# Kernel tuning notes

Measured on AMD Instinct MI355X. Metric: run time of the kernel, lower is better.

Reference implementation:

```python
"""Hybrid bidirectional encoder trunk: 4 layers of parallel head groups (Hymba-style).

Each layer is one gated mixer sub-layer over the residual stream:
  h = RMSNorm(x)
  [f_in | q | k | v | gate] = h @ W_in        (one combined input projection)
  Fourier group : Re(DFT2 over (positions, group channels)) per channel group -> per-group linear map
  Diff-attn group: two softmax maps per head, (A1 - lambda*A2) @ V, QK-norm + partial rotary, sub-RMSNorm
  y = concat([fourier_out, attn_out]) * silu(gate)
  x = x + y @ W_out
16 learned meta tokens are prepended before layer 0 and dropped at the end.

Inputs:
  x            (BATCH, SEQ, D_MODEL)
  meta_tokens  (N_META, D_MODEL)
  norm_gain    (DEPTH, D_MODEL)
  w_in         (DEPTH, D_MODEL, IN_WIDTH)
  w_fourier    (DEPTH, N_FOURIER_GROUPS, FOURIER_GROUP_DIM, FOURIER_GROUP_DIM)
  q_norm_gain, k_norm_gain, lambda_q1, lambda_k1, lambda_q2, lambda_k2  (DEPTH, HEAD_DIM)
  subln_gain   (DEPTH, V_HEAD_DIM)
  w_out        (DEPTH, MIX_WIDTH, D_MODEL)
Output: (BATCH, SEQ, D_MODEL)
"""
import math
import jax, jax.numpy as jnp
from jax import lax

D_MODEL = 1024
BATCH = 8
SEQ = 4096
DEPTH = 4

MIX_WIDTH = D_MODEL
FOURIER_WIDTH = MIX_WIDTH // 2
ATTN_WIDTH = MIX_WIDTH - FOURIER_WIDTH
N_FOURIER_GROUPS = 4
FOURIER_GROUP_DIM = FOURIER_WIDTH // N_FOURIER_GROUPS
N_ATTN_HEADS = 4
HEAD_DIM = ATTN_WIDTH // (2 * N_ATTN_HEADS)
V_HEAD_DIM = 2 * HEAD_DIM
QK_WIDTH = N_ATTN_HEADS * 2 * HEAD_DIM
V_WIDTH = N_ATTN_HEADS * V_HEAD_DIM
IN_WIDTH = FOURIER_WIDTH + 2 * QK_WIDTH + V_WIDTH + MIX_WIDTH
ROT_DIM = HEAD_DIM // 4
ROPE_THETA = 500000.0
N_META = 16
Q_BLOCK = 128
NORM_EPS = 1e-6


def rms_norm(x, g, eps=NORM_EPS):
    xf = x.astype(jnp.float32)
    y = xf * lax.rsqrt(jnp.mean(xf * xf, axis=-1, keepdims=True) + eps)
    return y.astype(x.dtype) * g


def rope_tables(length):
    inv_freq = ROPE_THETA ** (-jnp.arange(0, ROT_DIM, 2, dtype=jnp.float32) / ROT_DIM)
    pos = jnp.arange(length, dtype=jnp.float32)
    ang = pos[:, None] * inv_freq[None, :]
    return jnp.cos(ang), jnp.sin(ang)


def apply_partial_rotary(x, cos, sin):
    xr = x[..., :ROT_DIM].astype(jnp.float32)
    half = ROT_DIM // 2
    x1, x2 = xr[..., :half], xr[..., half:]
    c = cos[None, :, None, None, :]
    s = sin[None, :, None, None, :]
    rot = jnp.concatenate([x1 * c - x2 * s, x2 * c + x1 * s], axis=-1)
    return jnp.concatenate([rot.astype(x.dtype), x[..., ROT_DIM:]], axis=-1)


def fourier_mixer(f_in, w_f):
    b, l, _ = f_in.shape
    u = f_in.reshape(b, l, N_FOURIER_GROUPS, FOURIER_GROUP_DIM).astype(jnp.float32)
    f = jnp.fft.fft2(u, axes=(1, 3), norm="ortho").real.astype(f_in.dtype)
    out = jnp.einsum('blgc,gce->blge', f, w_f)
    return out.reshape(b, l, FOURIER_WIDTH)


def diff_attention(q, k, v, lam):
    b, l = q.shape[0], q.shape[1]
    seq = l - N_META
    scale = HEAD_DIM ** -0.5
    vf = v.astype(jnp.float32)
    lam_f = lam.astype(jnp.float32)

    def attend(qb):
        s = jnp.einsum('bqhcd,bkhcd->bhcqk', qb, k).astype(jnp.float32) * scale
        p = jax.nn.softmax(s, axis=-1)
        a = p[:, :, 0] - lam_f * p[:, :, 1]
        o = jnp.einsum('bhqk,bkhd->bqhd', a, vf)
        return o.astype(v.dtype)

    o_meta = attend(q[:, :N_META])
    nb = seq // Q_BLOCK
    q_real = q[:, N_META:].reshape(b, nb, Q_BLOCK, N_ATTN_HEADS, 2, HEAD_DIM)
    o_real = lax.map(attend, jnp.moveaxis(q_real, 1, 0))
    o_real = jnp.moveaxis(o_real, 0, 1).reshape(b, seq, N_ATTN_HEADS, V_HEAD_DIM)
    return jnp.concatenate([o_meta, o_real], axis=1)


def setup_inputs(seed: int = 0) -> dict:
    key = jax.random.key(seed)
    ks = jax.random.split(key, 16)
    f32 = jnp.float32
    x = jax.random.normal(ks[0], (BATCH, SEQ, D_MODEL), f32)
    meta_tokens = jax.random.normal(ks[1], (N_META, D_MODEL), f32)
    norm_gain = 1.0 + 0.02 * jax.random.normal(ks[2], (DEPTH, D_MODEL), f32)
    w_in = jax.random.normal(ks[3], (DEPTH, D_MODEL, IN_WIDTH), f32) * D_MODEL ** -0.5
    w_fourier = jax.random.normal(ks[4], (DEPTH, N_FOURIER_GROUPS, FOURIER_GROUP_DIM, FOURIER_GROUP_DIM), f32) * FOURIER_GROUP_DIM ** -0.5
    q_norm_gain = 1.0 + 0.02 * jax.random.normal(ks[5], (DEPTH, HEAD_DIM), f32)
    k_norm_gain = 1.0 + 0.02 * jax.random.normal(ks[6], (DEPTH, HEAD_DIM), f32)
    lambda_q1 = 0.1 * jax.random.normal(ks[7], (DEPTH, HEAD_DIM), f32)
    lambda_k1 = 0.1 * jax.random.normal(ks[8], (DEPTH, HEAD_DIM), f32)
    lambda_q2 = 0.1 * jax.random.normal(ks[9], (DEPTH, HEAD_DIM), f32)
    lambda_k2 = 0.1 * jax.random.normal(ks[10], (DEPTH, HEAD_DIM), f32)
    subln_gain = 1.0 + 0.02 * jax.random.normal(ks[11], (DEPTH, V_HEAD_DIM), f32)
    w_out = jax.random.normal(ks[12], (DEPTH, MIX_WIDTH, D_MODEL), f32) * MIX_WIDTH ** -0.5
    return {"x": x, "meta_tokens": meta_tokens, "norm_gain": norm_gain, "w_in": w_in,
            "w_fourier": w_fourier, "q_norm_gain": q_norm_gain, "k_norm_gain": k_norm_gain,
            "lambda_q1": lambda_q1, "lambda_k1": lambda_k1, "lambda_q2": lambda_q2,
            "lambda_k2": lambda_k2, "subln_gain": subln_gain, "w_out": w_out}


def reference(x, meta_tokens, norm_gain, w_in, w_fourier, q_norm_gain, k_norm_gain,
              lambda_q1, lambda_k1, lambda_q2, lambda_k2, subln_gain, w_out):
    b = x.shape[0]
    meta = jnp.broadcast_to(meta_tokens[None].astype(x.dtype), (b, N_META, D_MODEL))
    h_res = jnp.concatenate([meta, x], axis=1)
    l = h_res.shape[1]
    cos, sin = rope_tables(l)
    splits = [FOURIER_WIDTH, FOURIER_WIDTH + QK_WIDTH, FOURIER_WIDTH + 2 * QK_WIDTH,
              FOURIER_WIDTH + 2 * QK_WIDTH + V_WIDTH]

    for li in range(DEPTH):
        lambda_init = 0.8 - 0.6 * math.exp(-0.3 * li)
        h = rms_norm(h_res, norm_gain[li])
        proj = h @ w_in[li]
        f_in, q, k, v, gate = jnp.split(proj, splits, axis=-1)

        f_out = fourier_mixer(f_in, w_fourier[li])

        q = q.reshape(b, l, N_ATTN_HEADS, 2, HEAD_DIM)
        k = k.reshape(b, l, N_ATTN_HEADS, 2, HEAD_DIM)
        v = v.reshape(b, l, N_ATTN_HEADS, V_HEAD_DIM)
        q = apply_partial_rotary(rms_norm(q, q_norm_gain[li]), cos, sin)
        k = apply_partial_rotary(rms_norm(k, k_norm_gain[li]), cos, sin)
        lam = (jnp.exp(jnp.sum(lambda_q1[li].astype(jnp.float32) * lambda_k1[li].astype(jnp.float32)))
               - jnp.exp(jnp.sum(lambda_q2[li].astype(jnp.float32) * lambda_k2[li].astype(jnp.float32)))
               + lambda_init)
        o = diff_attention(q, k, v, lam)
        o = rms_norm(o, subln_gain[li]) * (1.0 - lambda_init)
        a_out = o.reshape(b, l, V_WIDTH)

        y = jnp.concatenate([f_out, a_out], axis=-1) * jax.nn.silu(gate)
        h_res = h_res + y @ w_out[li]

    return h_res[:, N_META:]
```

## Files before the change

### kernel.hip

```cpp
#include <hip/hip_runtime.h>
#include <hip/hip_bf16.h>
#include <hip/hip_cooperative_groups.h>
#include <cstdio>
#include <cstdint>
namespace cg = cooperative_groups;

#ifndef MULTI_LAUNCH
#define MULTI_LAUNCH 0
#endif

typedef unsigned short u16;
using bf16x8 = __attribute__((ext_vector_type(8))) short;
using s16x4  = __attribute__((ext_vector_type(4))) short;
using f32x4  = __attribute__((ext_vector_type(4))) float;
using f32x16 = __attribute__((ext_vector_type(16))) float;
using u32x4  = __attribute__((ext_vector_type(4))) unsigned;
using u32x2  = __attribute__((ext_vector_type(2))) unsigned;

constexpr int NB = 8, SEQ = 4096, NMETA = 16, L = 4112, DM = 1024, DEPTH = 4;
constexpr int R = NB * L;
constexpr int RP = 33024;
constexpr int INW = 3072;
constexpr int NH = 4;
constexpr int LP = 4224;
// ... 423 lines not shown
      const float* rope = (const float*)(ws + OFF_ROPE);
      u16* dbase = (u16*)(ws + (isq ? OFF_QN : OFF_KN));
#pragma unroll
      for (int ai = 0; ai < 2; ++ai)
#pragma unroll
        for (int m = 0; m < 4; ++m) {
          const int row = rbase + ai * 128 + m * 16;
          const bool valid = row < R;
          const int rowc = valid ? row : 0;
          int b, l; row_bl(rowc, valid ? b0 : 0, b, l);
          const float sc = scv[ai][m];
          f32x4 v00 = acc[ai][0][m][0] * sc, v01 = acc[ai][0][m][1] * sc, v10 = acc[ai][1][m][0] * sc, v11 = acc[ai][1][m][1] * sc;
          float ss = 0.f;
#pragma unroll
          for (int j = 0; j < 4; ++j) ss += v00[j] * v00[j] + v01[j] * v01[j] + v10[j] * v10[j] + v11[j] * v11[j];
          ss += __shfl_xor(ss, 16); ss += __shfl_xor(ss, 32);
          const float rq = rsqrtf(ss * (1.0f / 64.f) + EPS) * qsc;
          v00 = v00 * g00 * rq; v01 = v01 * g01 * rq; v10 = v10 * g10 * rq; v11 = v11 * g11 * rq;
          const f32x4 c0 = *(const f32x4*)(rope + l * 16), c1 = *(const f32x4*)(rope + l * 16 + 4), s0 = *(const f32x4*)(rope + l * 16 + 8), s1 = *(const f32x4*)(rope + l * 16 + 12);
          f32x4 p0, p1;
#pragma unroll
          for (int j = 0; j < 4; ++j) { p0[j] = __shfl_xor(v00[j], 16); p1[j] = __shfl_xor(v01[j], 16); }
          if (fq == 0) { v00 = v00 * c0 - p0 * s0; v01 = v01 * c1 - p1 * s1; }
          else if (fq == 1) { v00 = v00 * c0 + p0 * s0; v01 = v01 * c1 + p1 * s1; }
          if (valid) {
            u16* dst = dbase + (((size_t)(b * NH + h)) * LP + l) * 128 + comp * 64 + 8 * fq;
            u32x4 w0 = {cvtpk(v00[0], v00[1]), cvtpk(v00[2], v00[3]), cvtpk(v01[0], v01[1]), cvtpk(v01[2], v01[3])};
            u32x4 w1 = {cvtpk(v10[0], v10[1]), cvtpk(v10[2], v10[3]), cvtpk(v11[0], v11[1]), cvtpk(v11[2], v11[3])};
            *(u32x4*)(dst) = w0; *(u32x4*)(dst + 32) = w1;
          }
          CBAR();
        }
    } else if (nt < 8) {
      const int cv = (nt - 6) * 256 + wc * 64;
      const int h = cv >> 7, dv = (cv & 127) + 8 * fq;
      u16* vt = (u16*)(ws + OFF_VN);
#pragma unroll
      for (int ai = 0; ai < 2; ++ai)
#pragma unroll
        for (int m = 0; m < 4; ++m) {
          const int row = rbase + ai * 128 + m * 16;
          if (row < R) {
            int b, l; row_bl(row, b0, b, l);
            const float sc = scv[ai][m];
            const int o = l & 15;
            const int pos = (l & ~15) + 8 * ((o >> 2) & 1) + 4 * (o >> 3) + (o & 3);
            u16* dst = vt + ((size_t)(b * NH + h) * 128 + dv) * LP + pos;
#pragma unroll
            for (int bj = 0; bj < 2; ++bj)
#pragma unroll
              for (int n = 0; n < 2; ++n)
#pragma unroll
                for (int j = 0; j < 4; ++j) dst[(size_t)(bj * 32 + n * 4 + j) * LP] = f2bf(acc[ai][bj][m][n][j] * sc);
          }
          CBAR();
        }
    } else {
      u16* gg = (u16*)(ws + OFF_GG);
      const int cgc = (nt - 8) * 256 + wc * 64 + 8 * fq;
#pragma unroll
      for (int ai = 0; ai < 2; ++ai)
#pragma unroll
        for (int m = 0; m < 4; ++m) {
          const int row = rbase + ai * 128 + m * 16;
          if (row < R) {
            const float sc = scv[ai][m];
            u16* dst = gg + (size_t)row * DM + cgc;
#pragma unroll
            for (int bj = 0; bj < 2; ++bj) {
              f32x4 a = acc[ai][bj][m][0] * sc, c = acc[ai][bj][m][1] * sc;
#pragma unroll
              for (int j = 0; j < 4; ++j) { a[j] = a[j] * __builtin_amdgcn_rcpf(1.0f + __expf(-a[j])); c[j] = c[j] * __builtin_amdgcn_rcpf(1.0f + __expf(-c[j])); }
              u32x4 w = {cvtpk(a[0], a[1]), cvtpk(a[2], a[3]), cvtpk(c[0], c[1]), cvtpk(c[2], c[3])};
              *(u32x4*)(dst + bj * 32) = w;
            }
          }
          CBAR();
        }
    }
  }
};
DI void phaseA(const P2& p, int li, char* smem, int mode, int pn, unsigned* sig) {
  pg8::Gemm g; g.A = (const u16*)(p.ws + OFF_XB); g.Bt = (const u16*)(p.ws + OFF_WIN) + (size_t)li * INW * DM; g.M = RP; g.N = INW; g.K = DM;
  pg8::Order S; S.mode = mode; S.st.init(RP - 256, INW, gridDim.x, blockIdx.x); S.pm = RP / 256 - 1; S.pn = pn; S.sig = sig; S.bready = nullptr;
  EpiA E; E.ws = p.ws; E.li = li;
  pg8::gemm_phase((PG8_LAS unsigned char*)smem, g, S, E);
}

struct EpiC {
  char* ws; float* out; const float* x; const float* meta; int li;
  DI void operator()(const f32x4 (&acc)[2][2][4][2], const pg8::Unit& u, int wr, int wc, int fr, int fq) const {
    const int mt = u.pm, nt = u.pn;
    const bool last = (li == DEPTH - 1), first = (li == 0);
    u16* xb = (u16*)(ws + OFF_XB);
    float* rsp = (float*)(ws + OFF_RSS);
    const int b0 = (mt * 256) / L;
    const int rbase = mt * 256 + wr * 64 + fr;
    const int cb = nt * 256 + wc * 32 + 8 * fq;
#pragma unroll
    for (int ai = 0; ai < 2; ++ai)
#pragma unroll
      for (int m = 0; m < 4; ++m) {
        const int row = rbase + ai * 128 + m * 16;
        const bool valid = row < R;
        float ss = 0.f;
        if (valid) {
          int b, l; row_bl(row, b0, b, l);
          u16* xr = xb + (size_t)row * DM + cb;
          const float* xin = (l < NMETA ? meta + (size_t)l * DM : x + ((size_t)b * SEQ + (l - NMETA)) * DM) + cb;
          float* orow = out + ((size_t)b * SEQ + (l - NMETA)) * DM + cb;
#pragma unroll
          for (int bj = 0; bj < 2; ++bj) {
            f32x4 a, c;
            if (first) { a = *(const f32x4*)(xin + bj * 128); c = *(const f32x4*)(xin + bj * 128 + 4); }
            else { const u32x4 w = *(const u32x4*)(xr + bj * 128);
              a = f32x4{__uint_as_float(w[0] << 16), __uint_as_float(w[0] & 0xffff0000u), __uint_as_float(w[1] << 16), __uint_as_float(w[1] & 0xffff0000u)};
              c = f32x4{__uint_as_float(w[2] << 16), __uint_as_float(w[2] & 0xffff0000u), __uint_as_float(w[3] << 16), __uint_as_float(w[3] & 0xffff0000u)}; }
            a += acc[ai][bj][m][0]; c += acc[ai][bj][m][1];
            if (last) { if (l >= NMETA) { *(f32x4*)(orow + bj * 128) = a; *(f32x4*)(orow + bj * 128 + 4) = c; } }
            else { u32x4 w = {cvtpk(a[0], a[1]), cvtpk(a[2], a[3]), cvtpk(c[0], c[1]), cvtpk(c[2], c[3])}; *(u32x4*)(xr + bj * 128) = w; }
#pragma unroll
            for (int j = 0; j < 4; ++j) ss += a[j] * a[j] + c[j] * c[j];
          }
        }
        ss += __shfl_xor(ss, 16); ss += __shfl_xor(ss, 32);
        if (valid && !last && fq == 0) rsp[(size_t)row * 16 + nt * 4 + wc] = ss;
        if (m == 1 || m == 3) CBAR();
      }
  }
};
DI void phaseC(const P2& p, int li, char* smem, int mode, int pn, unsigned* sig) {
  pg8::Gemm g; g.A = (const u16*)(p.ws + OFF_GY); g.Bt = (const u16*)(p.ws + OFF_WOUT) + (size_t)li * DM * DM; g.M = RP; g.N = DM; g.K = DM;
  pg8::Order S; S.mode = mode; S.st.init(li == DEPTH - 1 ? RP : RP - 256, DM, gridDim.x, blockIdx.x); S.pm = RP / 256 - 1; S.pn = pn; S.sig = sig;
  S.bready = nullptr;
  EpiC E; E.ws = p.ws; E.out = p.out; E.x = p.x; E.meta = p.meta; E.li = li;
  pg8::gemm_phase((PG8_LAS unsigned char*)smem, g, S, E);
}

#define KSWZ(row, colB) ((row) * 256 + ((colB) ^ (((row) & 15) << 4)))
DI int v_st(int k, int c) { const int kk = (k & ~0xC) | ((k & 4) << 1) | ((k & 8) >> 1); return ((kk >> 3) * 4 + (c >> 5)) * 512 + ((kk & 7) * 32 + (c & 31)) * 2; }
DI int v_rd_base(int lane) { return ((lane & 3) << 3) | (((lane >> 2) & 3) << 6) | (((lane >> 4) & 1) << 5) | (((lane >> 5) & 1) << 8); }
constexpr int v_rd_off(int d0, int ks, int half) { return d0 * 512 + ks * 4096 + half * 2048; }
template <int OFF> DI s16x4 tr_read(int vb) {
  s16x4 r; asm volatile("ds_read_b64_tr_b16 %0, %1 offset:%2" : "=&v"(r) : "v"(vb), "i"(OFF) : "memory"); return r;
}
template <int D0> DI void pv_one(f32x16& od, int vb, bf16x8 pa0, bf16x8 pa1, bf16x8 pa2, bf16x8 pa3) {
  const s16x4 l0 = tr_read<v_rd_off(D0, 0, 0)>(vb), h0 = tr_read<v_rd_off(D0, 0, 1)>(vb), l1 = tr_read<v_rd_off(D0, 1, 0)>(vb), h1 = tr_read<v_rd_off(D0, 1, 1)>(vb);
  const s16x4 l2 = tr_read<v_rd_off(D0, 2, 0)>(vb), h2 = tr_read<v_rd_off(D0, 2, 1)>(vb), l3 = tr_read<v_rd_off(D0, 3, 0)>(vb), h3 = tr_read<v_rd_off(D0, 3, 1)>(vb);
  asm volatile("s_waitcnt lgkmcnt(0)" ::: "memory"); __builtin_amdgcn_sched_barrier(0);
#define PKV(Lo, Hi) (bf16x8){Lo[0], Lo[1], Lo[2], Lo[3], Hi[0], Hi[1], Hi[2], Hi[3]}
  od = MFMA32(pa0, PKV(l0, h0), od);
  od = MFMA32(pa1, PKV(l1, h1), od);
  od = MFMA32(pa2, PKV(l2, h2), od);
  od = MFMA32(pa3, PKV(l3, h3), od);
#undef PKV
}

DI void attn_tile(const P2& p, int li, int item, char* smem) {
  const int tid = opaque_tid(), wid = tid >> 6, lane = tid & 63, r32 = lane & 31, hi = lane >> 5;
  const int cm = wid >> 2, rg = wid & 3;
  const int bh = item / 33, qb = item - bh * 33;
  const int b = bh >> 2, h = bh & 3;
  const u16* Qh = (const u16*)(p.ws + OFF_QN) + (size_t)bh * LP * 128;
  const u16* Kh = (const u16*)(p.ws + OFF_KN) + (size_t)bh * LP * 128;
  const u16* Vh = (const u16*)(p.ws + OFF_VN) + (size_t)bh * 128 * LP;
  const float* cst = (const float*)(p.ws + OFF_CST) + li * 8;
  const float lam = cst[0], oml = cst[1];
  const int lq = qb * 128 + rg * 32 + r32;
  bf16x8 qr[4];
#pragma unroll
  for (int d0 = 0; d0 < 4; ++d0) qr[d0] = *(const bf16x8*)(Qh + (size_t)lq * 128 + cm * 64 + d0 * 16 + hi * 8);
  const int sr = tid >> 4, sc = (tid & 15) * 8;
  const int kst0 = KSWZ(sr, sc * 2), kst1 = KSWZ(32 + sr, sc * 2);
  const int vrow = tid >> 3, vch = tid & 7;
  const int vst0 = 16384 + vrow * 128 + ((vch ^ ((vrow >> 1) & 7)) << 4), vst1 = vst0 + 64 * 128;
  int voff[4];
#pragma unroll
  for (int ks = 0; ks < 4; ++ks) voff[ks] = 16384 + r32 * 128 + (((2 * ks + hi) ^ ((r32 >> 1) & 7)) << 4);
  int koff[4];
#pragma unroll
  for (int d0 = 0; d0 < 4; ++d0) koff[d0] = r32 * 256 + ((cm * 128 + d0 * 32 + hi * 16) ^ ((r32 & 15) << 4));
  f32x16 o[4];
#pragma unroll
  for (int d = 0; d < 4; ++d)
#pragma unroll
    for (int r = 0; r < 16; ++r) o[d][r] = 0.f;
  float lsum = 0.f;
  u32x4 gk0, gk1, gv0, gv1;
  f32x16 pA0, pA1, pB0, pB1;
  bf16x8 pa0, pa1, pa2, pa3;
#define SBAR() __builtin_amdgcn_sched_barrier(0)
  const u16* kp_ = Kh + (size_t)sr * 128 + sc; const u16* vp_ = Vh + (size_t)vrow * LP + vch * 8;
#define LOADT(jt) do { gk0 = *(const u32x4*)(kp_); gk1 = *(const u32x4*)(kp_ + 32 * 128); \
    gv0 = *(const u32x4*)(vp_); gv1 = *(const u32x4*)(vp_ + (size_t)64 * LP); kp_ += 64 * 128; vp_ += 64; } while (0)
#define WRITET(ro) do { *(u32x4*)(smem + (ro) + kst0) = gk0; *(u32x4*)(smem + (ro) + kst1) = gk1; \
    *(u32x4*)(smem + (ro) + vst0) = gv0; *(u32x4*)(smem + (ro) + vst1) = gv1; } while (0)
#define QKMM(P0, P1, kb_) do { _Pragma("unroll") for (int d0 = 0; d0 < 4; ++d0) { \
      const bf16x8 b0_ = *(const bf16x8*)((kb_) + koff[d0]); const bf16x8 b1_ = *(const bf16x8*)((kb_) + koff[d0] + 8192); \
      P0 = MFMA32(b0_, qr[d0], P0); P1 = MFMA32(b1_, qr[d0], P1); } } while (0)
  \
  \
#define QKT(P0, P1, ro, MASKED) do { const char* kb_ = smem + (ro); \
    _Pragma("unroll") for (int r = 0; r < 16; ++r) { P0[r] = 0.f; P1[r] = 0.f; } \
    QKMM(P0, P1, kb_); \
    if (MASKED) { _Pragma("unroll") for (int r = 8; r < 16; ++r) P0[r] = -1e30f; _Pragma("unroll") for (int r = 0; r < 16; ++r) P1[r] = -1e30f; } } while (0)
#define EXPS(P0, P1) do { _Pragma("unroll") for (int r = 0; r < 16; ++r) { P0[r] = __builtin_amdgcn_exp2f(P0[r]); P1[r] = __builtin_amdgcn_exp2f(P1[r]); } } while (0)
#define EXPH(P, B0_) do { _Pragma("unroll") for (int r = 0; r < 8; ++r) P[(B0_) + r] = __builtin_amdgcn_exp2f(P[(B0_) + r]); } while (0)
#define PK4(P, BASE, OUT) do { u32x4 w = {cvtpk(P[BASE + 0], P[BASE + 1]), cvtpk(P[BASE + 2], P[BASE + 3]), cvtpk(P[BASE + 4], P[BASE + 5]), cvtpk(P[BASE + 6], P[BASE + 7])}; \
    OUT = *reinterpret_cast<bf16x8*>(&w); } while (0)
#define PACK(P0, P1) do { float s0_ = P0[0], s1_ = P0[1], s2_ = P0[2], s3_ = P0[3]; \
    _Pragma("unroll") for (int r = 4; r < 16; r += 4) { s0_ = addf(s0_, P0[r]); s1_ = addf(s1_, P0[r + 1]); s2_ = addf(s2_, P0[r + 2]); s3_ = addf(s3_, P0[r + 3]); } \
    _Pragma("unroll") for (int r = 0; r < 16; r += 4) { s0_ = addf(s0_, P1[r]); s1_ = addf(s1_, P1[r + 1]); s2_ = addf(s2_, P1[r + 2]); s3_ = addf(s3_, P1[r + 3]); } \
    lsum += (s0_ + s1_) + (s2_ + s3_); \
    PK4(P0, 0, pa0); PK4(P0, 8, pa1); PK4(P1, 0, pa2); PK4(P1, 8, pa3); } while (0)
#define PVD(D0, vb) do { const bf16x8 v0_ = *(const bf16x8*)((vb) + voff[0] + (D0) * 4096), v1_ = *(const bf16x8*)((vb) + voff[1] + (D0) * 4096); \
    const bf16x8 v2_ = *(const bf16x8*)((vb) + voff[2] + (D0) * 4096), v3_ = *(const bf16x8*)((vb) + voff[3] + (D0) * 4096); \
    o[D0] = MFMA32(pa0, v0_, o[D0]); o[D0] = MFMA32(pa1, v1_, o[D0]); o[D0] = MFMA32(pa2, v2_, o[D0]); o[D0] = MFMA32(pa3, v3_, o[D0]); } while (0)
#define STEP(C0, C1, N0, N1, jj, NX, MASKED) do { const int j_ = (jj); \
    if (j_ + 2 < NKT) WRITET(r2); \
    if (j_ + 3 < NKT) LOADT(j_ + 3); \
    SBAR(); \
    if (act) { if (NX) QKT(N0, N1, r1, MASKED); \
    PACK(C0, C1); } \
    SBAR(); \
    if (act) { const char* vb_ = smem + r0; \
      PVD(0, vb_); if (NX) EXPH(N0, 0); \
      PVD(1, vb_); if (NX) EXPH(N0, 8); \
      PVD(2, vb_); if (NX) EXPH(N1, 0); \
      PVD(3, vb_); if (NX) EXPH(N1, 8); } \
    SBAR(); \
    __syncthreads(); \
    { const int t_ = r0; r0 = r1; r1 = r2; r2 = t_; } } while (0)
  int r0 = 0, r1 = 32768, r2 = 65536;
  LOADT(0); WRITET(0); LOADT(1); WRITET(32768); LOADT(2);
  __syncthreads();
  const bool act = (qb < 32) || (rg == 0);
  QKT(pA0, pA1, 0, 0); EXPS(pA0, pA1);
  for (int j = 0; j < NKT - 3; j += 2) {
    STEP(pA0, pA1, pB0, pB1, j, 1, 0);
    STEP(pB0, pB1, pA0, pA1, j + 1, 1, 0);
  }
  STEP(pA0, pA1, pB0, pB1, NKT - 3, 1, 0);
  STEP(pB0, pB1, pA0, pA1, NKT - 2, 1, 1);
  STEP(pA0, pA1, pB0, pB1, NKT - 1, 0, 0);
#undef STEP
#undef PVD
#undef PACK
#undef PK4
#undef EXPS
#undef EXPH
#undef QKT
#undef QKMM
#undef LOADT
#undef WRITET
  lsum += __shfl_xor(lsum, 32);
  float inv = 1.0f / lsum; if (cm == 1) inv *= lam;
  float* li_l = (float*)(smem + 98304) + wid * 32;
  if (hi == 0) li_l[r32] = inv;
  __syncthreads();
  float rl[16];
#pragma unroll
  for (int r = 0; r < 16; ++r) rl[r] = li_l[crow(r, hi)];
#pragma unroll
  for (int d = 0; d < 4; ++d)
#pragma unroll
    for (int r = 0; r < 16; ++r) o[d][r] *= rl[r];
  float* xbuf = (float*)smem + rg * 4096;
  if (cm == 1) {
#pragma unroll
    for (int d = 0; d < 4; ++d)
#pragma unroll
      for (int r = 0; r < 16; ++r) xbuf[crow(r, hi) * 128 + d * 32 + r32] = o[d][r];
  }
  __syncthreads();
  if (cm == 0) {
    u16* gy = (u16*)(p.ws + OFF_GY); const u16* gg = (const u16*)(p.ws + OFF_GG);
    const float* sg = (const float*)(p.ws + OFF_SMALL) + 512 + li * 128;
    const float s0 = sg[r32], s1 = sg[32 + r32], s2 = sg[64 + r32], s3 = sg[96 + r32];
#pragma unroll
    for (int r = 0; r < 16; ++r) {
      const int rr = crow(r, hi);
      const float v0 = o[0][r] - xbuf[rr * 128 + r32], v1 = o[1][r] - xbuf[rr * 128 + 32 + r32];
      const float v2 = o[2][r] - xbuf[rr * 128 + 64 + r32], v3 = o[3][r] - xbuf[rr * 128 + 96 + r32];
      float ss = v0 * v0 + v1 * v1 + v2 * v2 + v3 * v3;
      ss += __shfl_xor(ss, 1); ss += __shfl_xor(ss, 2); ss += __shfl_xor(ss, 4); ss += __shfl_xor(ss, 8); ss += __shfl_xor(ss, 16);
      const float rinv = rsqrtf(ss * (1.0f / 128.f) + EPS) * oml;
      const int l = qb * 128 + rg * 32 + rr;
      if (l < L) {
        const size_t go = ((size_t)(b * L + l)) * DM + 512 + h * 128 + r32;
        u16* g = gy + go; const u16* gi = gg + go;
        g[0]  = f2bf(v0 * rinv * s0 * bf2f(gi[0]));
        g[32] = f2bf(v1 * rinv * s1 * bf2f(gi[32]));
        g[64] = f2bf(v2 * rinv * s2 * bf2f(gi[64]));
        g[96] = f2bf(v3 * rinv * s3 * bf2f(gi[96]));
      }
    }
  }
  __syncthreads();
}

DI void fourier_tile(const P2& p, int li, int item, char* smem) {
  const int tid = opaque_tid(), wid = tid >> 6, lane = tid & 63, fr = lane & 15, fq = lane >> 4;
  const int qd = wid >> 2, wq = wid & 3;
  const int b = item / 68, rem = item - b * 68, g = rem / 17, kt = rem - g * 17;
  const u16* Cm = (const u16*)(p.ws + OFF_CM); const u16* Sm = (const u16*)(p.ws + OFF_SM);
  const u16* uta = (const u16*)(p.ws + OFF_UTA); const u16* utb = (const u16*)(p.ws + OFF_UTB);
  char* As = smem; char* Bs = smem + 65536;
  const int srow = tid >> 3, scc = tid & 7;
  const int soff = srow * 128 + ((scc ^ ((srow >> 1) & 7)) << 4);
  const u16* cgp = Cm + (size_t)(kt * 128 + srow) * KP + scc * 8;
  const u16* sgp = Sm + (size_t)(kt * 128 + srow) * KP + scc * 8;
  const u16* uap = uta + ((size_t)(b * 512 + g * 128 + srow)) * KP + scc * 8;
  const u16* ubp = utb + ((size_t)(b * 512 + g * 128 + srow)) * KP + scc * 8;
  u32x4 raA[4], ruaA[2], rubA[2], raB[4], ruaB[2], rubB[2];
#define FLOAD(ra, rua, rub, k2) do { ra[0] = *(const u32x4*)(cgp + (k2) * 64); ra[1] = *(const u32x4*)(cgp + (size_t)64 * KP + (k2) * 64); \
    ra[2] = *(const u32x4*)(sgp + (k2) * 64); ra[3] = *(const u32x4*)(sgp + (size_t)64 * KP + (k2) * 64); \
    rua[0] = *(const u32x4*)(uap + (k2) * 64); rua[1] = *(const u32x4*)(uap + (size_t)64 * KP + (k2) * 64); \
    rub[0] = *(const u32x4*)(ubp + (k2) * 64); rub[1] = *(const u32x4*)(ubp + (size_t)64 * KP + (k2) * 64); } while (0)
#define FWRITE(ra, rua, rub, bf) do { _Pragma("unroll") for (int i = 0; i < 4; ++i) *(u32x4*)(As + (bf) * 32768 + soff + i * 8192) = ra[i]; \
    _Pragma("unroll") for (int i = 0; i < 2; ++i) { u32x4 ev, ov; \
      _Pragma("unroll") for (int d = 0; d < 4; ++d) { const unsigned ua_ = rua[i][d], ub_ = rub[i][d]; \
        const float al = __uint_as_float(ua_ << 16), ah = __uint_as_float(ua_ & 0xffff0000u); \
        const float bl = __uint_as_float(ub_ << 16), bh_ = __uint_as_float(ub_ & 0xffff0000u); \
        ev[d] = cvtpk(al + bl, ah + bh_); ov[d] = cvtpk(al - bl, ah - bh_); } \
      *(u32x4*)(Bs + (bf) * 32768 + soff + i * 8192) = ev; *(u32x4*)(Bs + (bf) * 32768 + 16384 + soff + i * 8192) = ov; } } while (0)
  f32x4 acc[8][2];
#pragma unroll
  for (int m = 0; m < 8; ++m) { acc[m][0] = f32x4{0.f, 0.f, 0.f, 0.f}; acc[m][1] = f32x4{0.f, 0.f, 0.f, 0.f}; }
  const int aoff0 = (qd * 128 + fr) * 128, boff0 = (qd * 128 + wq * 32 + fr) * 128, swz = fr >> 1;
  constexpr int NK2 = KP / 64;
#define FCOMP(buf) do { const char* Ab = As + (buf) * 32768; const char* Bb = Bs + (buf) * 32768; \
    _Pragma("unroll") for (int ks = 0; ks < 2; ++ks) { const int co = ((ks * 4 + fq) ^ swz) << 4; bf16x8 af[8], bfr[2]; \
      _Pragma("unroll") for (int m = 0; m < 8; ++m) af[m] = *(const bf16x8*)(Ab + aoff0 + m * 2048 + co); \
      _Pragma("unroll") for (int n = 0; n < 2; ++n) bfr[n] = *(const bf16x8*)(Bb + boff0 + n * 2048 + co); \
      _Pragma("unroll") for (int m = 0; m < 8; ++m) _Pragma("unroll") for (int n = 0; n < 2; ++n) acc[m][n] = MFMA16(af[m], bfr[n], acc[m][n]); } } while (0)
  FLOAD(raA, ruaA, rubA, 0); FWRITE(raA, ruaA, rubA, 0); FLOAD(raB, ruaB, rubB, 1); FLOAD(raA, ruaA, rubA, 2);
  __syncthreads();
  for (int k2 = 0; k2 < NK2; k2 += 2) {
    FCOMP(0);
    if (k2 + 1 < NK2) { FWRITE(raB, ruaB, rubB, 1); if (k2 + 3 < NK2) FLOAD(raB, ruaB, rubB, k2 + 3); }
    __syncthreads();
    if (k2 + 1 < NK2) {
      FCOMP(1);
      if (k2 + 2 < NK2) { FWRITE(raA, ruaA, rubA, 0); if (k2 + 4 < NK2) FLOAD(raA, ruaA, rubA, k2 + 4); }
      __syncthreads();
    }
  }
#undef FLOAD
#undef FWRITE
#undef FCOMP
#pragma unroll
  for (int m = 0; m < 8; ++m)
#pragma unroll
    for (int n = 0; n < 2; ++n)
#pragma unroll
      for (int j = 0; j < 4; ++j) {
        const int row = m * 16 + fq * 4 + j, col = qd * 128 + wq * 32 + n * 16 + fr;
        *(u16*)(smem + row * 512 + ((((col >> 3) ^ (row & 15))) << 4) + (col & 7) * 2) = f2bf(acc[m][n][j]);
      }
  __syncthreads();
  f32x4 accP[8], accQ[8];
#pragma unroll
  for (int n = 0; n < 8; ++n) { accP[n] = f32x4{0.f, 0.f, 0.f, 0.f}; accQ[n] = f32x4{0.f, 0.f, 0.f, 0.f}; }
  const u16* Mb = (const u16*)(p.ws + OFF_MCS) + ((size_t)(li * 4 + g) * 128) * 256;
  const int arow = wid * 16 + fr;
#pragma unroll
  for (int ks = 0; ks < 8; ++ks) {
    const bf16x8 a = *(const bf16x8*)(smem + arow * 512 + (((ks * 4 + fq) ^ fr) << 4));
#pragma unroll
    for (int n = 0; n < 8; ++n) {
      const bf16x8 bb = *(const bf16x8*)(Mb + (size_t)(n * 16 + fr) * 256 + ks * 32 + fq * 8);
      if (ks < 4) accP[n] = MFMA16(a, bb, accP[n]); else accQ[n] = MFMA16(a, bb, accQ[n]);
    }
  }
  u16* gy = (u16*)(p.ws + OFF_GY); const u16* gg = (const u16*)(p.ws + OFF_GG);
#pragma unroll
  for (int n = 0; n < 8; ++n)
#pragma unroll
    for (int j = 0; j < 4; ++j) {
      const int kk = kt * 128 + wid * 16 + fq * 4 + j;
      const int e = n * 16 + fr;
      const float P = accP[n][j], Q = accQ[n][j];
      if (kk <= LH) {
        const size_t o1 = ((size_t)(b * L + kk)) * DM + g * 128 + e;
        gy[o1] = f2bf((P + Q) * bf2f(gg[o1]));
        if (kk >= 1 && kk < LH) {
          const size_t o2 = ((size_t)(b * L + (L - kk))) * DM + g * 128 + e;
          gy[o2] = f2bf((P - Q) * bf2f(gg[o2]));
        }
      }
    }
  __syncthreads();
}

constexpr int N_ATT = NB * NH * 33;
constexpr int N_FOU = NB * 4 * 17;
#ifndef REPA
#define REPA 1
#endif
#ifndef REPB
#define REPB 1
#endif
#ifndef REPB_MODE
#define REPB_MODE 0
#endif
DI void phaseB(const P2& p, int li, char* smem, int rep) {
  int* qb_ = (int*)(p.ws + OFF_Q) + (li * 2 + rep) * 256;
  unsigned* bdone = (unsigned*)(p.ws + OFF_Q) + (li * 2) * 256 + 128;
  int* s_item = (int*)(smem + 131072);
  unsigned* sig1 = (unsigned*)(p.ws + OFF_CNT) + 40 + 2 * li + 1;
  const int myx = (int)(__builtin_amdgcn_s_getreg((3 << 11) | 20) & 7u);
  int d = 0;
  for (;;) {
    if (threadIdx.x == 0) {
      int dd = d, idx = -1, xq = 0;
      while (dd < 8) {
        xq = (myx + dd) & 7;
        idx = atomicAdd(qb_ + xq * 16, 1);
        if (idx < 200) break;
        idx = -1; ++dd;
      }
      s_item[0] = idx; s_item[1] = xq; s_item[3] = dd;
    }
    __syncthreads();
    const int idx = __builtin_amdgcn_readfirstlane(s_item[0]), xq = __builtin_amdgcn_readfirstlane(s_item[1]);
    d = __builtin_amdgcn_readfirstlane(s_item[3]);
    __syncthreads();
    if (idx < 0) break;
    const int grp = idx / 50, r = idx - grp * 50;
    int isf, sub;
    if (grp < 3) { const int f0 = (r * 17) / 50, f1 = ((r + 1) * 17) / 50; isf = f1 > f0; sub = isf ? f0 : r - f0; }
    else { isf = r >= 33; sub = isf ? r - 33 : r; }
    const int pair = xq + 8 * grp, bat = pair >> 2;
    if (bat == NB - 1) wait_sig(sig1, 96u);
    if (!isf) attn_tile(p, li, pair * 33 + sub, smem);
    else fourier_tile(p, li, bat * 68 + (pair & 3) * 17 + sub, smem);
  }
}

__global__ void __launch_bounds__(512) mega(Params p, int ph_begin, int ph_end) {
  __shared__ __attribute__((aligned(16))) char smem[131072 + 64 + 1024];
  if (ph_begin == 0) {
    phase0(p);
    if (ph_end > 1) cg::this_grid().sync();
  }
  P2 q; q.out = p.out; q.ws = p.ws; q.x = p.x; q.meta = p.meta;
  unsigned nbar = 0;
#pragma clang loop unroll(disable)
  for (int ph = (ph_begin < 1 ? 1 : ph_begin); ph < ph_end; ++ph) {
    const int li = (ph - 1) / 3, s = (ph - 1) % 3;
    unsigned* sig0 = (unsigned*)(q.ws + OFF_CNT) + 40 + 2 * li;
    unsigned* sig1 = sig0 + 1;
    const int bx = blockIdx.x;
    { int mode = -1, lc = li;
      if (s == 2) mode = 0; else if (s == 1 && li > 0 && bx < 4) { mode = 1; lc = li - 1; }
      if (mode >= 0) phaseC(q, lc, smem, mode, bx, sig0); }
    { int mode = -1;
      if (s == 0) mode = 0; else if (s == 1 && bx >= 4 && bx < 16) { mode = 1; wait_sig(sig0, li > 0 ? 32u : 0u); }
      if (mode >= 0) phaseA(q, li, smem, mode, bx - 4, sig1); }
    if (s == 1) { for (int rep = 0; rep < REPB; ++rep) phaseB(q, li, smem, rep); }
    if (ph + 1 < ph_end) { ++nbar; grid_barrier((unsigned*)(q.ws + OFF_CNT) + 32, nbar * gridDim.x); }
  }
}

extern "C" void kernel_launch(void* const* d_in, const int* in_sizes, int n_in, void* d_out, int out_size, void* d_ws, size_t ws_size, hipStream_t stream) {
  if (ws_size < WS_END) { fprintf(stderr, "workspace too small: %zu < %zu\n", ws_size, (size_t)WS_END); return; }
  Params p{};
  p.x = (const float*)d_in[0]; p.meta = (const float*)d_in[1]; p.norm_gain = (const float*)d_in[2]; p.w_in = (const float*)d_in[3];
  p.w_f = (const float*)d_in[4]; p.qg = (const float*)d_in[5]; p.kg = (const float*)d_in[6]; p.lq1 = (const float*)d_in[7];
  p.lk1 = (const float*)d_in[8]; p.lq2 = (const float*)d_in[9]; p.lk2 = (const float*)d_in[10]; p.subln = (const float*)d_in[11];
  p.w_out = (const float*)d_in[12]; p.out = (float*)d_out; p.ws = (char*)d_ws;
  constexpr int NPH = 1 + 3 * DEPTH;
#if MULTI_LAUNCH
  for (int ph = 0; ph < NPH; ++ph) hipLaunchKernelGGL(mega, dim3(256), dim3(512), 0, stream, p, ph, ph + 1);
#else
  static int grid_blocks = 0;
  if (!grid_blocks) {
    int dev = 0, cus = 0, per_cu = 0;
    hipGetDevice(&dev);
    hipDeviceGetAttribute(&cus, hipDeviceAttributeMultiprocessorCount, dev);
    hipOccupancyMaxActiveBlocksPerMultiprocessor(&per_cu, mega, 512, 0);
    if (per_cu < 1) per_cu = 1;
    grid_blocks = cus * 1;
  }
  int b0 = 0, b1 = NPH;
  void* args[] = {&p, &b0, &b1};
  hipError_t e = hipLaunchCooperativeKernel((void*)mega, dim3(grid_blocks), dim3(512), args, 0, stream);
  if (e != hipSuccess) fprintf(stderr, "cooperative launch failed: %s (grid %d)\n", hipGetErrorString(e), grid_blocks);
#endif
}
```

Measured before the change: 4.812 ms.

## Exploit DFT conjugate symmetry to halve Fourier tiles and reuse loaded operands

Each Fourier tile now computes both frequency k and its mirror LH-k from the same loaded A/B fragments. The mirror's contribution comes from sign-flipped B operands (XOR of the sign bit on alternating elements), so the tile count per batch-group drops from 17 to 9 and the DFT basis loads are shared across the two outputs. The second stage runs in two passes over the accumulators, and the work-queue split sizes are updated to match. The k-loop pipeline is simplified to single-stage register prefetch. In exchange, accumulator register pressure doubles, which risks spills or lower occupancy, and prefetch depth is reduced.

```diff
diff --git a/kernel.hip b/kernel.hip
--- a/kernel.hip
+++ b/kernel.hip
@@ -749,7 +749,7 @@
 DI void fourier_tile(const P2& p, int li, int item, char* smem) {
   const int tid = opaque_tid(), wid = tid >> 6, lane = tid & 63, fr = lane & 15, fq = lane >> 4;
   const int qd = wid >> 2, wq = wid & 3;
-  const int b = item / 68, rem = item - b * 68, g = rem / 17, kt = rem - g * 17;
+  const int b = item / 36, rem = item - b * 36, g = rem / 9, kt = rem - g * 9;
   const u16* Cm = (const u16*)(p.ws + OFF_CM); const u16* Sm = (const u16*)(p.ws + OFF_SM);
   const u16* uta = (const u16*)(p.ws + OFF_UTA); const u16* utb = (const u16*)(p.ws + OFF_UTB);
   char* As = smem; char* Bs = smem + 65536;
@@ -759,7 +759,7 @@
   const u16* sgp = Sm + (size_t)(kt * 128 + srow) * KP + scc * 8;
   const u16* uap = uta + ((size_t)(b * 512 + g * 128 + srow)) * KP + scc * 8;
   const u16* ubp = utb + ((size_t)(b * 512 + g * 128 + srow)) * KP + scc * 8;
-  u32x4 raA[4], ruaA[2], rubA[2], raB[4], ruaB[2], rubB[2];
+  u32x4 raA[4], ruaA[2], rubA[2];
 #define FLOAD(ra, rua, rub, k2) do { ra[0] = *(const u32x4*)(cgp + (k2) * 64); ra[1] = *(const u32x4*)(cgp + (size_t)64 * KP + (k2) * 64); \
     ra[2] = *(const u32x4*)(sgp + (k2) * 64); ra[3] = *(const u32x4*)(sgp + (size_t)64 * KP + (k2) * 64); \
     rua[0] = *(const u32x4*)(uap + (k2) * 64); rua[1] = *(const u32x4*)(uap + (size_t)64 * KP + (k2) * 64); \
@@ -771,77 +771,95 @@
         const float bl = __uint_as_float(ub_ << 16), bh_ = __uint_as_float(ub_ & 0xffff0000u); \
         ev[d] = cvtpk(al + bl, ah + bh_); ov[d] = cvtpk(al - bl, ah - bh_); } \
       *(u32x4*)(Bs + (bf) * 32768 + soff + i * 8192) = ev; *(u32x4*)(Bs + (bf) * 32768 + 16384 + soff + i * 8192) = ov; } } while (0)
-  f32x4 acc[8][2];
-#pragma unroll
-  for (int m = 0; m < 8; ++m) { acc[m][0] = f32x4{0.f, 0.f, 0.f, 0.f}; acc[m][1] = f32x4{0.f, 0.f, 0.f, 0.f}; }
+  f32x4 acc[8][2], acc2[8][2];
+#pragma unroll
+  for (int m = 0; m < 8; ++m) { acc[m][0] = f32x4{0.f, 0.f, 0.f, 0.f}; acc[m][1] = f32x4{0.f, 0.f, 0.f, 0.f}; acc2[m][0] = f32x4{0.f, 0.f, 0.f, 0.f}; acc2[m][1] = f32x4{0.f, 0.f, 0.f, 0.f}; }
+  const bf16x8 sgn = {0, (short)0x8000, 0, (short)0x8000, 0, (short)0x8000, 0, (short)0x8000};
   const int aoff0 = (qd * 128 + fr) * 128, boff0 = (qd * 128 + wq * 32 + fr) * 128, swz = fr >> 1;
   constexpr int NK2 = KP / 64;
 #define FCOMP(buf) do { const char* Ab = As + (buf) * 32768; const char* Bb = Bs + (buf) * 32768; \
-    _Pragma("unroll") for (int ks = 0; ks < 2; ++ks) { const int co = ((ks * 4 + fq) ^ swz) << 4; bf16x8 af[8], bfr[2]; \
-      _Pragma("unroll") for (int m = 0; m < 8; ++m) af[m] = *(const bf16x8*)(Ab + aoff0 + m * 2048 + co); \
-      _Pragma("unroll") for (int n = 0; n < 2; ++n) bfr[n] = *(const bf16x8*)(Bb + boff0 + n * 2048 + co); \
-      _Pragma("unroll") for (int m = 0; m < 8; ++m) _Pragma("unroll") for (int n = 0; n < 2; ++n) acc[m][n] = MFMA16(af[m], bfr[n], acc[m][n]); } } while (0)
-  FLOAD(raA, ruaA, rubA, 0); FWRITE(raA, ruaA, rubA, 0); FLOAD(raB, ruaB, rubB, 1); FLOAD(raA, ruaA, rubA, 2);
+    _Pragma("unroll") for (int ks = 0; ks < 2; ++ks) { const int co = ((ks * 4 + fq) ^ swz) << 4; \
+      const bf16x8 bf0 = *(const bf16x8*)(Bb + boff0 + co), bf1 = *(const bf16x8*)(Bb + boff0 + 2048 + co); \
+      const bf16x8 bal0 = bf0 ^ sgn, bal1 = bf1 ^ sgn; \
+      _Pragma("unroll") for (int mh = 0; mh < 2; ++mh) { bf16x8 af[4]; \
+        _Pragma("unroll") for (int m = 0; m < 4; ++m) af[m] = *(const bf16x8*)(Ab + aoff0 + (mh * 4 + m) * 2048 + co); \
+        _Pragma("unroll") for (int m = 0; m < 4; ++m) { acc[mh * 4 + m][0] = MFMA16(af[m], bf0, acc[mh * 4 + m][0]); acc[mh * 4 + m][1] = MFMA16(af[m], bf1, acc[mh * 4 + m][1]); \
+          acc2[mh * 4 + m][0] = MFMA16(af[m], bal0, acc2[mh * 4 + m][0]); acc2[mh * 4 + m][1] = MFMA16(af[m], bal1, acc2[mh * 4 + m][1]); } } } } while (0)
+  FLOAD(raA, ruaA, rubA, 0); FWRITE(raA, ruaA, rubA, 0);
   __syncthreads();
-  for (int k2 = 0; k2 < NK2; k2 += 2) {
-    FCOMP(0);
-    if (k2 + 1 < NK2) { FWRITE(raB, ruaB, rubB, 1); if (k2 + 3 < NK2) FLOAD(raB, ruaB, rubB, k2 + 3); }
+  for (int k2 = 0; k2 < NK2; ++k2) {
+    const int buf = k2 & 1;
+    if (k2 + 1 < NK2) FLOAD(raA, ruaA, rubA, k2 + 1);
+    FCOMP(buf);
+    if (k2 + 1 < NK2) FWRITE(raA, ruaA, rubA, buf ^ 1);
     __syncthreads();
-    if (k2 + 1 < NK2) {
-      FCOMP(1);
-      if (k2 + 2 < NK2) { FWRITE(raA, ruaA, rubA, 0); if (k2 + 4 < NK2) FLOAD(raA, ruaA, rubA, k2 + 4); }
-      __syncthreads();
-    }
   }
 #undef FLOAD
 #undef FWRITE
 #undef FCOMP
-#pragma unroll
-  for (int m = 0; m < 8; ++m)
-#pragma unroll
-    for (int n = 0; n < 2; ++n)
-#pragma unroll
-      for (int j = 0; j < 4; ++j) {
-        const int row = m * 16 + fq * 4 + j, col = qd * 128 + wq * 32 + n * 16 + fr;
-        *(u16*)(smem + row * 512 + ((((col >> 3) ^ (row & 15))) << 4) + (col & 7) * 2) = f2bf(acc[m][n][j]);
-      }
-  __syncthreads();
-  f32x4 accP[8], accQ[8];
-#pragma unroll
-  for (int n = 0; n < 8; ++n) { accP[n] = f32x4{0.f, 0.f, 0.f, 0.f}; accQ[n] = f32x4{0.f, 0.f, 0.f, 0.f}; }
+  u16* gy = (u16*)(p.ws + OFF_GY); const u16* gg = (const u16*)(p.ws + OFF_GG);
   const u16* Mb = (const u16*)(p.ws + OFF_MCS) + ((size_t)(li * 4 + g) * 128) * 256;
   const int arow = wid * 16 + fr;
-#pragma unroll
-  for (int ks = 0; ks < 8; ++ks) {
-    const bf16x8 a = *(const bf16x8*)(smem + arow * 512 + (((ks * 4 + fq) ^ fr) << 4));
-#pragma unroll
-    for (int n = 0; n < 8; ++n) {
-      const bf16x8 bb = *(const bf16x8*)(Mb + (size_t)(n * 16 + fr) * 256 + ks * 32 + fq * 8);
-      if (ks < 4) accP[n] = MFMA16(a, bb, accP[n]); else accQ[n] = MFMA16(a, bb, accQ[n]);
-    }
-  }
-  u16* gy = (u16*)(p.ws + OFF_GY); const u16* gg = (const u16*)(p.ws + OFF_GG);
-#pragma unroll
-  for (int n = 0; n < 8; ++n)
-#pragma unroll
-    for (int j = 0; j < 4; ++j) {
-      const int kk = kt * 128 + wid * 16 + fq * 4 + j;
-      const int e = n * 16 + fr;
-      const float P = accP[n][j], Q = accQ[n][j];
-      if (kk <= LH) {
-        const size_t o1 = ((size_t)(b * L + kk)) * DM + g * 128 + e;
-        gy[o1] = f2bf((P + Q) * bf2f(gg[o1]));
-        if (kk >= 1 && kk < LH) {
-          const size_t o2 = ((size_t)(b * L + (L - kk))) * DM + g * 128 + e;
-          gy[o2] = f2bf((P - Q) * bf2f(gg[o2]));
+#pragma clang loop unroll(disable)
+  for (int pass = 0; pass < 2; ++pass) {
+#pragma unroll
+    for (int m = 0; m < 8; ++m)
+#pragma unroll
+      for (int n = 0; n < 2; ++n)
+#pragma unroll
+        for (int j = 0; j < 4; ++j) {
+          const int row = m * 16 + fq * 4 + j, col = qd * 128 + wq * 32 + n * 16 + fr;
+          *(u16*)(smem + row * 512 + ((((col >> 3) ^ (row & 15))) << 4) + (col & 7) * 2) = f2bf(acc[m][n][j]);
+        }
+    __syncthreads();
+    f32x4 accP[8], accQ[8];
+#pragma unroll
+    for (int n = 0; n < 8; ++n) { accP[n] = f32x4{0.f, 0.f, 0.f, 0.f}; accQ[n] = f32x4{0.f, 0.f, 0.f, 0.f}; }
+#pragma clang loop unroll(disable)
+    for (int ks = 0; ks < 4; ++ks) {
+      const bf16x8 a = *(const bf16x8*)(smem + arow * 512 + (((ks * 4 + fq) ^ fr) << 4));
+#pragma unroll
+      for (int n = 0; n < 8; ++n) {
+        const bf16x8 bb = *(const bf16x8*)(Mb + (size_t)(n * 16 + fr) * 256 + ks * 32 + fq * 8);
+        accP[n] = MFMA16(a, bb, accP[n]);
+      }
+    }
+#pragma clang loop unroll(disable)
+    for (int ks = 4; ks < 8; ++ks) {
+      const bf16x8 a = *(const bf16x8*)(smem + arow * 512 + (((ks * 4 + fq) ^ fr) << 4));
+#pragma unroll
+      for (int n = 0; n < 8; ++n) {
+        const bf16x8 bb = *(const bf16x8*)(Mb + (size_t)(n * 16 + fr) * 256 + ks * 32 + fq * 8);
+        accQ[n] = MFMA16(a, bb, accQ[n]);
+      }
+    }
+    const float sq = pass ? -1.f : 1.f;
+#pragma unroll
+    for (int n = 0; n < 8; ++n)
+#pragma unroll
+      for (int j = 0; j < 4; ++j) {
+        const int k0 = kt * 128 + wid * 16 + fq * 4 + j;
+        const int kk = pass ? LH - k0 : k0;
+        const bool ok = (k0 <= LH / 2) && !(pass && k0 == LH / 2);
+        const int e = n * 16 + fr;
+        const float P = accP[n][j], Q = accQ[n][j] * sq;
+        if (ok) {
+          const size_t o1 = ((size_t)(b * L + kk)) * DM + g * 128 + e;
+          gy[o1] = f2bf((P + Q) * bf2f(gg[o1]));
+          if (kk >= 1 && kk < LH) {
+            const size_t o2 = ((size_t)(b * L + (L - kk))) * DM + g * 128 + e;
+            gy[o2] = f2bf((P - Q) * bf2f(gg[o2]));
+          }
         }
       }
-    }
-  __syncthreads();
+    __syncthreads();
+#pragma unroll
+    for (int m = 0; m < 8; ++m) { acc[m][0] = acc2[m][0]; acc[m][1] = acc2[m][1]; }
+  }
 }
 
 constexpr int N_ATT = NB * NH * 33;
-constexpr int N_FOU = NB * 4 * 17;
+constexpr int N_FOU = NB * 4 * 9;
 #ifndef REPA
 #define REPA 1
 #endif
@@ -864,7 +882,7 @@
       while (dd < 8) {
         xq = (myx + dd) & 7;
         idx = atomicAdd(qb_ + xq * 16, 1);
-        if (idx < 200) break;
+        if (idx < 168) break;
         idx = -1; ++dd;
       }
       s_item[0] = idx; s_item[1] = xq; s_item[3] = dd;
@@ -874,14 +892,14 @@
     d = __builtin_amdgcn_readfirstlane(s_item[3]);
     __syncthreads();
     if (idx < 0) break;
-    const int grp = idx / 50, r = idx - grp * 50;
+    const int grp = idx / 42, r = idx - grp * 42;
     int isf, sub;
-    if (grp < 3) { const int f0 = (r * 17) / 50, f1 = ((r + 1) * 17) / 50; isf = f1 > f0; sub = isf ? f0 : r - f0; }
+    if (grp < 3) { const int f0 = (r * 9) / 42, f1 = ((r + 1) * 9) / 42; isf = f1 > f0; sub = isf ? f0 : r - f0; }
     else { isf = r >= 33; sub = isf ? r - 33 : r; }
     const int pair = xq + 8 * grp, bat = pair >> 2;
     if (bat == NB - 1) wait_sig(sig1, 96u);
     if (!isf) attn_tile(p, li, pair * 33 + sub, smem);
-    else fourier_tile(p, li, bat * 68 + (pair & 3) * 17 + sub, smem);
+    else fourier_tile(p, li, bat * 36 + (pair & 3) * 9 + sub, smem);
   }
 }
 
```

Result: no change. 4.769 ms (-0.9%).
